# Kernel tuning notes

Hardware: AMD Instinct MI355X
Metric: run time of the kernel (lower is better)

## Reference

```python
import math
import numpy as np
import jax
import jax.numpy as jnp
from jax import lax

D_MODEL = 1024
BATCH = 2
SEQ = 8192
DEPTH = 2

CTX_LEN = 256
GRID_W = 64
N_EVEN = (DEPTH + 1) // 2
N_ODD = DEPTH // 2

SSD_HEADS = 16
SSD_HEAD_DIM = 64
SSD_WIDTH = SSD_HEADS * SSD_HEAD_DIM
SSD_GROUPS = 2
SSD_STATE = 128
SSD_CHUNK = 128
CONV_K = 5
CONV_CH = SSD_WIDTH + 2 * SSD_GROUPS * SSD_STATE

GLA_HEADS = 4
GLA_KEY_DIM = 128
GLA_VAL_DIM = 256
GLA_K = GLA_HEADS * GLA_KEY_DIM
GLA_V = GLA_HEADS * GLA_VAL_DIM
GLA_RANK = 16
GLA_GATE_NORMALIZER = 16.0
GLA_CHUNK = 64

E_SPLITS = (SSD_WIDTH, CONV_CH, 2 * SSD_HEADS, GLA_K, GLA_K, GLA_V, GLA_V, 2 * GLA_RANK)
E_IN = SSD_WIDTH + CONV_CH + 2 * SSD_HEADS + 2 * GLA_K + 2 * GLA_V + 2 * GLA_RANK
E_MIX = SSD_WIDTH + GLA_V

ATT_HEADS = 16
ATT_KV_HEADS = 4
ATT_GROUP = ATT_HEADS // ATT_KV_HEADS
ATT_HEAD_DIM = 128
ATT_W = ATT_HEADS * ATT_HEAD_DIM
ATT_KV_W = ATT_KV_HEADS * ATT_HEAD_DIM
WINDOW = 128
ATT_BLOCK = 128
ROPE_BASE = 10000.0
ROPE_FREQS = ATT_HEAD_DIM // 4
O_IN = 2 * ATT_KV_W + 2 * ATT_W
NORM_EPS = 1e-6


def rms_norm(t, g):
    tf = t.astype(jnp.float32)
    y = tf * lax.rsqrt(jnp.mean(tf * tf, axis=-1, keepdims=True) + NORM_EPS)
    return (y * g.astype(jnp.float32)).astype(t.dtype)


def split_cols(t, sizes):
    idx = np.cumsum(np.array(sizes))[:-1].tolist()
    return jnp.split(t, idx, axis=-1)


def _flip(t):
    return jnp.flip(t, axis=1)


def adaln(cvec, w, b):
    mod = (jnp.dot(jax.nn.silu(cvec), w) + b)[:, None, :]
    return jnp.split(mod, 3, axis=-1)


def centered_dwconv(t, w, b):
    half = (w.shape[0] - 1) // 2
    out = lax.conv_general_dilated(t, w.astype(t.dtype)[:, None, :], window_strides=(1,), padding=[(half, half)],
                                   dimension_numbers=('NWC', 'WIO', 'NWC'), feature_group_count=t.shape[-1])
    return out + b.astype(t.dtype)


def ssd_scan(xs, dt, a, bm, cm, init):
    bsz, seq, _, hd = xs.shape
    T = SSD_CHUNK
    nc = seq // T
    G, R, N = SSD_GROUPS, SSD_HEADS // SSD_GROUPS, SSD_STATE
    xdt = (xs * dt[..., None]).reshape(bsz, nc, T, G, R, hd)
    cs = jnp.cumsum((dt * a).reshape(bsz, nc, T, G, R), axis=2)
    bm = bm.reshape(bsz, nc, T, G, N)
    cm = cm.reshape(bsz, nc, T, G, N)
    incl = jnp.tril(jnp.ones((T, T), bool))[:, :, None, None]
    seg = jnp.exp(jnp.where(incl, cs[:, :, :, None] - cs[:, :, None, :], -jnp.inf))
    cb = jnp.einsum('bcign,bcjgn->bcijg', cm, bm)
    y_diag = jnp.einsum('bcijg,bcijgr,bcjgrp->bcigrp', cb, seg, xdt)
    u = jnp.einsum('bctgn,bctgr,bctgrp->bcgrpn', bm, jnp.exp(cs[:, :, -1:] - cs), xdt)
    chunk_decay = jnp.exp(cs[:, :, -1])

    def step(state, inp):
        d, uc = inp
        return d[..., None, None] * state + uc, state

    final, starts = lax.scan(step, init, (jnp.moveaxis(chunk_decay, 1, 0), jnp.moveaxis(u, 1, 0)))
    starts = jnp.moveaxis(starts, 0, 1)
    y_off = jnp.einsum('bcign,bcigr,bcgrpn->bcigrp', cm, jnp.exp(cs), starts)
    return (y_diag + y_off).reshape(bsz, seq, SSD_HEADS, hd), final


def ssd_mixer(z, xbc, dt_raw, conv_w, conv_b, dt_bias, a_log, d_skip, norm_g, init):
    bsz, seq, _ = z.shape
    xbc = jax.nn.silu(centered_dwconv(xbc, conv_w, conv_b))
    xs, bm, cm = split_cols(xbc, (SSD_WIDTH, SSD_GROUPS * SSD_STATE, SSD_GROUPS * SSD_STATE))
    xs = xs.reshape(bsz, seq, SSD_HEADS, SSD_HEAD_DIM)
    bm = bm.reshape(bsz, seq, SSD_GROUPS, SSD_STATE)
    cm = cm.reshape(bsz, seq, SSD_GROUPS, SSD_STATE)
    dt = jax.nn.softplus(dt_raw.reshape(bsz, seq, 2, SSD_HEADS) + dt_bias.astype(jnp.float32))
    a = -jnp.exp(a_log.astype(jnp.float32))
    y_f, fin_f = ssd_scan(xs, dt[:, :, 0], a[0], bm, cm, init[0])
    y_b, fin_b = ssd_scan(_flip(xs), _flip(dt[:, :, 1]), a[1], _flip(bm), _flip(cm), init[1])
    y = y_f + _flip(y_b) + d_skip.astype(jnp.float32)[:, None] * xs
    gsz = SSD_WIDTH // SSD_GROUPS
    y = y.reshape(bsz, seq, SSD_GROUPS, gsz) * jax.nn.silu(z).reshape(bsz, seq, SSD_GROUPS, gsz)
    y = rms_norm(y, norm_g.reshape(SSD_GROUPS, gsz))
    return y.reshape(bsz, seq, SSD_WIDTH), (fin_f, fin_b)


def gla_scan(q, k, v, lg, init):
    bsz, seq, nh, dk = q.shape
    dv = v.shape[-1]
    T = GLA_CHUNK
    nc = seq // T
    q = q.reshape(bsz, nc, T, nh, dk) * (dk ** -0.5)
    k = k.reshape(bsz, nc, T, nh, dk)
    v = v.reshape(bsz, nc, T, nh, dv)
    cs = jnp.cumsum(lg.reshape(bsz, nc, T, nh, dk), axis=2)
    q_dec = q * jnp.exp(cs)
    att = jnp.einsum('bcihd,bcjhd->bchij', q_dec, k * jnp.exp(-cs))
    att = jnp.where(jnp.tril(jnp.ones((T, T), bool)), att, 0.0)
    o_intra = jnp.einsum('bchij,bcjhe->bcihe', att, v)
    u = jnp.einsum('bcthd,bcthe->bchde', k * jnp.exp(cs[:, :, -1:] - cs), v)
    chunk_decay = jnp.exp(cs[:, :, -1])

    def step(state, inp):
        d, uc = inp
        return d[..., None] * state + uc, state

    final, starts = lax.scan(step, init, (jnp.moveaxis(chunk_decay, 1, 0), jnp.moveaxis(u, 1, 0)))
    starts = jnp.moveaxis(starts, 0, 1)
    o_inter = jnp.einsum('bcthd,bchde->bcthe', q_dec, starts)
    return (o_intra + o_inter).reshape(bsz, seq, nh, dv), final


def gla_mixer(q, k, v, g, g_lr, gate_w, gate_b, norm_g, init):
    bsz, seq, _ = q.shape
    lr = g_lr.reshape(bsz, seq, 2, GLA_RANK)
    logits = jnp.einsum('bldr,drk->bldk', lr, gate_w.astype(jnp.float32)) + gate_b.astype(jnp.float32)
    lg = (jax.nn.log_sigmoid(logits) / GLA_GATE_NORMALIZER).reshape(bsz, seq, 2, GLA_HEADS, GLA_KEY_DIM)
    qh = q.reshape(bsz, seq, GLA_HEADS, GLA_KEY_DIM)
    kh = k.reshape(bsz, seq, GLA_HEADS, GLA_KEY_DIM)
    vh = v.reshape(bsz, seq, GLA_HEADS, GLA_VAL_DIM)
    o_f, fin_f = gla_scan(qh, kh, vh, lg[:, :, 0], init[0])
    o_b, fin_b = gla_scan(_flip(qh), _flip(kh), _flip(vh), _flip(lg[:, :, 1]), init[1])
    o = rms_norm(o_f + _flip(o_b), norm_g.reshape(GLA_HEADS, GLA_VAL_DIM)).reshape(bsz, seq, GLA_V)
    return o * jax.nn.silu(g), (fin_f, fin_b)


def even_layer(x, xc, c, c_ctx, norm_g, mod_w, mod_b, w_in, conv_w, conv_b, dt_bias, a_log, d_skip,
               ssd_norm, gla_gate_w, gla_gate_b, gla_norm, w_out, update_ctx):
    f32 = jnp.float32

    def branch_inputs(stream, cvec):
        shift, scale, gate = adaln(cvec, mod_w, mod_b)
        h = rms_norm(stream, norm_g) * (1 + scale) + shift
        return [p.astype(f32) for p in split_cols(jnp.dot(h, w_in), E_SPLITS)], gate

    def mixers(parts, ssd_init, gla_init):
        z, xbc, dt_raw, q, k, v, g, g_lr = parts
        y_ssd, ssd_fin = ssd_mixer(z, xbc, dt_raw, conv_w, conv_b, dt_bias, a_log, d_skip, ssd_norm, ssd_init)
        y_gla, gla_fin = gla_mixer(q, k, v, g, g_lr, gla_gate_w, gla_gate_b, gla_norm, gla_init)
        return jnp.concatenate([y_ssd, y_gla], axis=-1), ssd_fin, gla_fin

    bsz = x.shape[0]
    ssd0 = jnp.zeros((bsz, SSD_GROUPS, SSD_HEADS // SSD_GROUPS, SSD_HEAD_DIM, SSD_STATE), f32)
    gla0 = jnp.zeros((bsz, GLA_HEADS, GLA_KEY_DIM, GLA_VAL_DIM), f32)
    ctx_parts, ctx_gate = branch_inputs(xc, c_ctx[None])
    y_c, ssd_fin, gla_fin = mixers(ctx_parts, (ssd0, ssd0), (gla0, gla0))
    lat_parts, lat_gate = branch_inputs(x, c)
    y, _, _ = mixers(lat_parts, ssd_fin, gla_fin)
    x = x + (lat_gate * jnp.dot(y, w_out)).astype(x.dtype)
    if update_ctx:
        xc = xc + (ctx_gate * jnp.dot(y_c, w_out)).astype(xc.dtype)
    return x, xc


def axial_rope_tables(seq):
    rows = seq // GRID_W
    row = jnp.repeat(jnp.arange(rows, dtype=jnp.float32), GRID_W)
    col = jnp.tile(jnp.arange(GRID_W, dtype=jnp.float32), rows)
    inv = 1.0 / (ROPE_BASE ** (jnp.arange(ROPE_FREQS, dtype=jnp.float32) / ROPE_FREQS))
    ang = jnp.stack([row[:, None] * inv, col[:, None] * inv], axis=1)
    return jnp.cos(ang), jnp.sin(ang)


def apply_axial_rope(t, cos, sin):
    bsz, seq, nh, dh = t.shape
    t = t.reshape(bsz, seq, nh, 2, 2, ROPE_FREQS)
    t1, t2 = t[..., 0, :], t[..., 1, :]
    cs = cos[None, :, None]
    sn = sin[None, :, None]
    return jnp.stack([t1 * cs - t2 * sn, t2 * cs + t1 * sn], axis=-2).reshape(bsz, seq, nh, dh)


def _heads(t, n):
    return t.reshape(t.shape[0], t.shape[1], n, ATT_HEAD_DIM)


def band_blocks(t, nb):
    tp = jnp.pad(t, ((0, 0), (ATT_BLOCK, ATT_BLOCK), (0, 0), (0, 0)))
    tp = tp.reshape(t.shape[0], nb + 2, ATT_BLOCK, t.shape[2], t.shape[3])
    return jnp.concatenate([tp[:, :-2], tp[:, 1:-1], tp[:, 2:]], axis=2)


def band_mask(nb, seq):
    qpos = jnp.arange(nb)[:, None] * ATT_BLOCK + jnp.arange(ATT_BLOCK)[None]
    kpos = (jnp.arange(nb)[:, None] - 1) * ATT_BLOCK + jnp.arange(3 * ATT_BLOCK)[None]
    inside = (kpos >= 0) & (kpos < seq)
    return (jnp.abs(qpos[:, :, None] - kpos[:, None, :]) <= WINDOW) & inside[:, None, :]


def attend_with_sink(qb, key_sets, sink):
    scores = []
    for k, _, mask in key_sets:
        spec = 'bnqhgd,bnkhd->bnhgqk' if k.ndim == 5 else 'bnqhgd,bkhd->bnhgqk'
        s = jnp.einsum(spec, qb, k)
        if mask is not None:
            s = jnp.where(mask[None, :, None, None], s, -jnp.inf)
        scores.append(s)
    sink_l = sink.reshape(ATT_KV_HEADS, ATT_GROUP)[None, None, :, :, None, None]
    m = sink_l
    for s in scores:
        m = jnp.maximum(m, jnp.max(s, axis=-1, keepdims=True))
    denom = jnp.exp(sink_l - m)[..., 0]
    out = 0.0
    for s, (_, v, _) in zip(scores, key_sets):
        p = jnp.exp(s - m)
        denom = denom + jnp.sum(p, axis=-1)
        spec = 'bnhgqk,bnkhd->bnqhgd' if v.ndim == 5 else 'bnhgqk,bkhd->bnqhgd'
        out = out + jnp.einsum(spec, p, v)
    return out / jnp.moveaxis(denom, -1, 2)[..., None]


def odd_layer(x, xc, c, c_ctx, norm_g, mod_w, mod_b, w_in, q_norm, k_norm, sink, w_out, update_ctx):
    f32 = jnp.float32
    bsz, seq, _ = x.shape
    n_ctx = xc.shape[1]
    scale = ATT_HEAD_DIM ** -0.5
# ... rest of the reference not shown
```

## Files before the change

### kernel.hip

```cpp
#include <hip/hip_runtime.h>
#include <hip/hip_cooperative_groups.h>
#include <stdint.h>
#include <math.h>
#include <cstdio>
namespace cg = cooperative_groups;
#ifndef PROBE_SKIP
#define PROBE_SKIP 0
#endif
#ifndef PROBE_MASK
#define PROBE_MASK 0u
#endif

typedef unsigned short bf16_t;
#define DEV __device__ __forceinline__

DEV float bf2f(bf16_t v) { return __uint_as_float(((unsigned)v) << 16); }
typedef float f32x2_t __attribute__((ext_vector_type(2))); typedef __bf16 bf16x2_t __attribute__((ext_vector_type(2)));
DEV unsigned pk2(float lo, float hi) { const f32x2_t v = {lo, hi}; const bf16x2_t b = __builtin_convertvector(v, bf16x2_t); return __builtin_bit_cast(unsigned, b); }
DEV bf16_t f2bf(float f) { return (bf16_t)(pk2(f, 0.f) & 0xffffu); }
DEV float fexp(float x) { return __builtin_amdgcn_exp2f(x * 1.4426950408889634f); }
DEV float siluf(float x) { return x / (1.f + fexp(-x)); }
DEV float silu_fast(float x) { return x * __builtin_amdgcn_rcpf(1.f + fexp(-x)); }
DEV float softplusf(float x) { return x > 20.f ? x : log1pf(fexp(x)); }
DEV float logsigmoidf(float x) { return fminf(x, 0.f) - log1pf(fexp(-fabsf(x))); }
// ... 70 lines not shown
    for (int ai = 0; ai < 2; ++ai)
#pragma unroll
        for (int m = 0; m < 4; ++m) { bf16_t* rowp = base + (size_t)(row0 + ai * HALF + m * 16) * ld + col0;
#pragma unroll
            for (int bj = 0; bj < 2; ++bj) { f32x4 v0 = acc[ai][bj][m][0], v1 = acc[ai][bj][m][1];
                if (act) { v0 = (f32x4){silu_e(v0[0]), silu_e(v0[1]), silu_e(v0[2]), silu_e(v0[3])}; v1 = (f32x4){silu_e(v1[0]), silu_e(v1[1]), silu_e(v1[2]), silu_e(v1[3])}; }
                u32x4 w; w.x = cvt_pk_bf16(v0[0], v0[1]); w.y = cvt_pk_bf16(v0[2], v0[3]); w.z = cvt_pk_bf16(v1[0], v1[1]); w.w = cvt_pk_bf16(v1[2], v1[3]);
                *(u32x4*)(rowp + bj * HALF) = w; } }
}
struct EpiProj0 {
    static constexpr bool PERM = true, AFTER_DRAIN = false;
    bf16_t *Y0, *XBC, *Q0, *K0, *V0; float* DTLR;
    __device__ __forceinline__ void operator()(const f32x4 (&acc)[2][2][4][2], const Unit& u, int wr, int wc, int fr, int fq) const {
        const int pn = u.pn;
        if (pn == 22) {
            if (wc < 2) { const int row0 = u.pm * BM + wr * 64 + fr;
#pragma unroll
                for (int ai = 0; ai < 2; ++ai)
#pragma unroll
                    for (int m = 0; m < 4; ++m) { float* rp = DTLR + (size_t)(row0 + ai * HALF + m * 16) * 64 + wc * 32 + 8 * fq; *(f32x4*)rp = acc[ai][0][m][0]; *(f32x4*)(rp + 4) = acc[ai][0][m][1]; } }
            return;
        }
        bf16_t* base; int ld, colt; bool act = false;
        if (pn < 8) { base = Y0; ld = 2048; colt = pn * 256; act = true; }
        else if (pn < 14) { base = XBC; ld = 1536; colt = (pn - 8) * 256; }
        else if (pn < 16) { base = Q0; ld = 512; colt = (pn - 14) * 256; }
        else if (pn < 18) { base = K0; ld = 512; colt = (pn - 16) * 256; }
        else { base = V0; ld = 1024; colt = (pn - 18) * 256; }
        store_unit_bf16(acc, base, ld, colt, act, u, wr, wc, fr, fq);
    }
};
struct EpiProj1 {
    static constexpr bool PERM = true, AFTER_DRAIN = false;
    bf16_t *K1, *V1, *Q1, *G1;
    __device__ __forceinline__ void operator()(const f32x4 (&acc)[2][2][4][2], const Unit& u, int wr, int wc, int fr, int fq) const {
        const int pn = u.pn; bf16_t* base; int ld, colt; bool act = false;
        if (pn < 2) { base = K1; ld = 512; colt = pn * 256; }
        else if (pn < 4) { base = V1; ld = 512; colt = (pn - 2) * 256; }
        else if (pn < 12) { base = Q1; ld = 2048; colt = (pn - 4) * 256; }
        else { base = G1; ld = 2048; colt = (pn - 12) * 256; act = true; }
        store_unit_bf16(acc, base, ld, colt, act, u, wr, wc, fr, fq);
    }
};
struct EpiResid {
    static constexpr bool PERM = false, AFTER_DRAIN = false;
    const float* res; float* out; const float* mod; bool do_store;
    __device__ __forceinline__ void operator()(const f32x4 (&acc)[2][2][4][2], const Unit& u, int wr, int wc, int fr, int fq) const {
        const int b = (u.pm * BM) / 8192; const float* gate = mod + b * 3072 + 2048;
        const int col0 = u.pn * BM + wc * 32 + 4 * fq;
        f32x4 gv[2][2];
#pragma unroll
        for (int bj = 0; bj < 2; ++bj)
#pragma unroll
            for (int n = 0; n < 2; ++n) gv[bj][n] = *(const f32x4*)(gate + col0 + bj * HALF + n * 16);
#pragma unroll
        for (int ai = 0; ai < 2; ++ai)
#pragma unroll
            for (int m = 0; m < 4; ++m) { const size_t off = (size_t)(u.pm * BM + ai * HALF + wr * 64 + m * 16 + fr) * 1024 + col0;
#pragma unroll
                for (int bj = 0; bj < 2; ++bj)
#pragma unroll
                    for (int n = 0; n < 2; ++n) { const f32x4 r = *(const f32x4*)(res + off + bj * HALF + n * 16); const f32x4 ov_ = r + gv[bj][n] * acc[ai][bj][m][n]; if (do_store) *(f32x4*)(out + off + bj * HALF + n * 16) = ov_; } }
    }
};
template <class Epi, class Sched, bool ALIGN_EPI = false, bool SP2 = false>
__device__ __forceinline__ void gemm_phase(PG8_LAS unsigned char* lds, const Gemm g, const Sched& S, const Epi& E) {
    const int tid = threadIdx.x, wid = __builtin_amdgcn_readfirstlane(tid >> 6), lane = tid & 63, wr = wid >> 2, wc = wid & 3, fr = lane & 15, fq = lane >> 4;
    const int K = g.K, nt = K / BK;
    unsigned voffA[2], voffB[2];
#pragma unroll
    for (int i = 0; i < 2; ++i) { int R, C; stage_rc(tid * 16 + i * 8192, R, C); const int Rb = Epi::PERM ? ((R & ~31) + perm32(R & 31)) : R;
        voffA[i] = (unsigned)(R * K + C) * 2u; voffB[i] = (unsigned)(Rb * K + C) * 2u; }
    const size_t kstep = (size_t)(BK * 2);
    const size_t hstep = (size_t)HALF * K * 2;
// ... 104 lines not shown
#undef PG8_WAIT_L
#undef PG8_BAR
#undef PG8_SCHED
}
}
#define LAS __attribute__((address_space(3)))
typedef unsigned v4u __attribute__((ext_vector_type(4)));
typedef float f32x4 __attribute__((ext_vector_type(4)));
typedef short bf16x8 __attribute__((ext_vector_type(8)));
#define LDS_WAIT() asm volatile("s_waitcnt lgkmcnt(0)" ::: "memory")
constexpr int NWAVES = 8;
constexpr int LDS_BYTES = 147456;
constexpr int MISC_OFF = 147456 - 128;

struct Params { const float* in[26]; float* out; unsigned char* ws; int ph_lo, ph_hi, rep, pad; };

DEV int virt_block() { const int G = (int)gridDim.x, b = (int)blockIdx.x; return (G % 8 == 0) ? (b % 8) * (G / 8) + b / 8 : b; }
DEV float wave_sum(float v) {
#pragma unroll
  for (int o = 1; o < 64; o <<= 1) v += __shfl_xor(v, o);
  return v;
}

DEV int w1_dest_row(int n) {
  if (n < 1024) return n;
  if (n < 2560) return 2048 + (n - 1024);
  if (n < 2592) return 5632 + (n - 2560);
  if (n < 3104) return 3584 + (n - 2592);
  if (n < 3616) return 4096 + (n - 3104);
  if (n < 4640) return 4608 + (n - 3616);
  if (n < 5664) return 1024 + (n - 4640);
  return n;
}
DEV void transpose_item(const float* W, int K, int N, int k0, int n0, bf16_t* WT, int drow0, LAS float* scr, int lane) {
#pragma unroll 8
  for (int i = 0; i < 32; ++i) { const int kk = 2 * i + (lane >> 5); scr[kk * 33 + (lane & 31)] = W[(size_t)(k0 + kk) * N + n0 + (lane & 31)]; }
  LDS_WAIT(); asm volatile("" ::: "memory");
  const int c = lane & 7;
#pragma unroll
  for (int j = 0; j < 4; ++j) { const int n = (lane >> 3) + 8 * j; const LAS float* s = scr + (8 * c) * 33 + n;
    v4u o; o.x = pk2(s[0 * 33], s[1 * 33]); o.y = pk2(s[2 * 33], s[3 * 33]); o.z = pk2(s[4 * 33], s[5 * 33]); o.w = pk2(s[6 * 33], s[7 * 33]);
    *(v4u*)(WT + (size_t)(drow0 + n) * K + k0 + 8 * c) = o; }
  LDS_WAIT(); asm volatile("" ::: "memory");
}
DEV void prologue_phase(const Params& p, LAS unsigned char* lds) {
  const int tid = threadIdx.x, lane = tid & 63, wave = tid >> 6;
  unsigned char* ws = p.ws;
  float* MOD = (float*)(ws + WS_MOD);
  {
    LAS float* sc = (LAS float*)lds;
    LAS float* part = (LAS float*)(lds + 12288);
    for (int i = tid; i < 3072; i += 512) { const int v = i >> 10, k = i & 1023; const float cv = v < 2 ? p.in[1][v * 1024 + k] : p.in[3][k]; sc[i] = siluf(cv); }
    __syncthreads();
    for (int task = blockIdx.x; task < 96; task += gridDim.x) {
      const int l = task / 48, n0 = (task % 48) * 64; const float* w = l ? p.in[19] : p.in[5]; const float* bb = l ? p.in[20] : p.in[6];
      const int col = tid & 63, ks = tid >> 6;
      float a0 = 0.f, a1 = 0.f, a2 = 0.f;
#pragma unroll 8
      for (int k = ks * 128; k < ks * 128 + 128; ++k) { const float wv = w[(size_t)k * 3072 + n0 + col]; a0 += sc[k] * wv; a1 += sc[1024 + k] * wv; a2 += sc[2048 + k] * wv; }
      part[(ks * 3 + 0) * 64 + col] = a0; part[(ks * 3 + 1) * 64 + col] = a1; part[(ks * 3 + 2) * 64 + col] = a2;
      __syncthreads();
      if (tid < 192) { const int v = tid >> 6; float s = bb[n0 + col];
#pragma unroll
        for (int q = 0; q < 8; ++q) s += part[(q * 3 + v) * 64 + col];
        MOD[(l * 3 + v) * 3072 + n0 + col] = s; }
      __syncthreads();
    }
  }
  if (blockIdx.x == gridDim.x - 1) { float* rope = (float*)(ws + WS_ROPE);
    for (int idx = tid; idx < 4096; idx += 512) { const int pos = idx >> 5, f = idx & 31; const float inv = 1.0f / powf(10000.f, (float)f / 32.f); const float ang = (float)pos * inv; rope[idx] = cosf(ang); rope[4096 + idx] = sinf(ang); } }
  { v4u* z = (v4u*)(ws + WS_W1T + (size_t)E_IN * 1024 * 2); const v4u zero = {0u, 0u, 0u, 0u};
    for (int i = blockIdx.x * 512 + tid; i < (E_INP - E_IN) * 1024 * 2 / 16; i += gridDim.x * 512) z[i] = zero; }
  __syncthreads();
  {
    LAS float* scr = (LAS float*)(lds + wave * 16384);
    const int gw = blockIdx.x * NWAVES + wave, NGW = gridDim.x * NWAVES;
    constexpr int I1 = 16 * 178;
    for (int it = gw; it < I1; it += NGW) { const int kb = it / 178, nb = it % 178; transpose_item(p.in[7], 1024, E_IN, 64 * kb, 32 * nb, (bf16_t*)(ws + WS_W1T), w1_dest_row(32 * nb), scr, lane); }
  }
}
DEV void late_weights(const Params& p, LAS unsigned char* lds, int vblock, int nvblocks) {
  const int lane = threadIdx.x & 63, wave = threadIdx.x >> 6; unsigned char* ws = p.ws;
  LAS float* scr = (LAS float*)(lds + wave * 16384);
  constexpr int I2 = 32 * 32, I3 = 16 * 160, I4 = 32 * 32;
  for (int it = vblock * NWAVES + wave; it < I2 + I3 + I4; it += nvblocks * NWAVES) {
    int r = it;
    if (r < I2) { const int kb = r / 32, nb = r % 32; transpose_item(p.in[17], 2048, 1024, 64 * kb, 32 * nb, (bf16_t*)(ws + WS_W2T), 32 * nb, scr, lane); continue; } r -= I2;
    if (r < I3) { const int kb = r / 160, nb = r % 160; transpose_item(p.in[21], 1024, O_IN, 64 * kb, 32 * nb, (bf16_t*)(ws + WS_W3T), 32 * nb, scr, lane); continue; } r -= I3;
    { const int kb = r / 32, nb = r % 32; transpose_item(p.in[25], 2048, 1024, 64 * kb, 32 * nb, (bf16_t*)(ws + WS_W4T), 32 * nb, scr, lane); }
  }
}
DEV void prep_phase(const float* xlat, const float* xctx, const float* g, const float* mod, bf16_t* H) {
  const int lane = threadIdx.x & 63, wave = threadIdx.x >> 6;
  for (int row = blockIdx.x * NWAVES + wave; row < MA; row += gridDim.x * NWAVES) {
    const float* src = row < ML ? xlat + (size_t)row * D : xctx + (size_t)(row - ML) * D;
    const float* m = mod + row_vec(row) * 3072;
    f32x4 v[4]; float ss = 0.f;
#pragma unroll
    for (int j = 0; j < 4; ++j) { v[j] = *(const f32x4*)(src + 4 * lane + 256 * j); ss += (v[j].x * v[j].x + v[j].y * v[j].y) + (v[j].z * v[j].z + v[j].w * v[j].w); }
    const float rstd = rsqrtf(wave_sum(ss) * (1.f / D) + EPS);
#pragma unroll
    for (int j = 0; j < 4; ++j) { const int k = 4 * lane + 256 * j;
      const f32x4 gg = *(const f32x4*)(g + k), sc = *(const f32x4*)(m + 1024 + k), sh = *(const f32x4*)(m + k);
      const f32x4 o = v[j] * rstd * gg * (sc + 1.f) + sh;
      *(unsigned long long*)(H + (size_t)row * D + k) = (unsigned long long)pk2(o.x, o.y) | ((unsigned long long)pk2(o.z, o.w) << 32); }
  }
}
template <class F> DEV void small_gemm(const bf16_t* A, int lda, const bf16_t* Bt, int ldb, int K, int Mrows, int Ncols, F f) {
  const int lane = threadIdx.x & 63, wid = threadIdx.x >> 6, mt = wid >> 2, nt = wid & 3, r = lane & 15, q = lane >> 4;
  const int ntn = Ncols / 64, ntasks = (Mrows / 32) * ntn;
  for (int task = blockIdx.x; task < ntasks; task += gridDim.x) {
    const int row0 = (task / ntn) * 32 + mt * 16, col0 = (task % ntn) * 64 + nt * 16;
    const bf16_t* ap = A + (size_t)(row0 + r) * lda + 8 * q; const bf16_t* bp = Bt + (size_t)(col0 + r) * ldb + 8 * q;
    f32x4 acc = {0.f, 0.f, 0.f, 0.f};
#pragma unroll 8
    for (int k = 0; k < K; k += 32) { const bf16x8 a = *(const bf16x8*)(ap + k), b = *(const bf16x8*)(bp + k); acc = __builtin_amdgcn_mfma_f32_16x16x32_bf16(a, b, acc, 0, 0, 0); }
#pragma unroll
    for (int j = 0; j < 4; ++j) f(row0 + q * 4 + j, col0 + r, acc[j]);
  }
}

// ... 34 lines not shown
#pragma unroll
          for (int e = 0; e < 8; ++e) { const float o = __shfl_xor(v[e], 4); v[e] = sgn ? (v[e] * cs[e] + o * sn[e]) : (v[e] * cs[e] - o * sn[e]); }
        }
        v4u ov; ov.x = pk2(v[0], v[1]); ov.y = pk2(v[2], v[3]); ov.z = pk2(v[4], v[5]); ov.w = pk2(v[6], v[7]);
        if (wr) { if (g == 0) *(v4u*)(K1 + (size_t)row * 512 + hl * 128 + d0) = ov; else *(v4u*)(Q1 + (size_t)row * 2048 + ((g - 1) * 4 + hl) * 128 + d0) = ov; }
      }
    }
  }
}
typedef short s16x4 __attribute__((ext_vector_type(4)));
DEV s16x4 tr_read(const LAS bf16_t* p) { return __builtin_bit_cast(s16x4, __builtin_amdgcn_ds_read_tr16_b64_v4i16((LAS s16x4*)p)); }
DEV void attn_phase(bf16_t* Q1, const bf16_t* K1, const bf16_t* V1, const bf16_t* G1, const float* sink, const float* qn, const float* kn, LAS unsigned char* lds, bool wr) {
  constexpr int KP = 136, VP = 144;
  LAS bf16_t* Ks = (LAS bf16_t*)lds;
  LAS bf16_t* Vs = (LAS bf16_t*)(lds + 2 * 64 * KP * 2);
  LAS float* dsc = (LAS float*)(lds + 2 * 64 * KP * 2 + 2 * 64 * VP * 2);
  const int tid = threadIdx.x, lane = tid & 63, wid = tid >> 6, r = lane & 15, Qd = lane >> 4;
  float mb;
  { float a = fmaxf(fabsf(qn[lane]), fabsf(qn[64 + lane])), b = fmaxf(fabsf(kn[lane]), fabsf(kn[64 + lane]));
#pragma unroll
    for (int o = 1; o < 64; o <<= 1) { a = fmaxf(a, __shfl_xor(a, o)); b = fmaxf(b, __shfl_xor(b, o)); }
    mb = a * b * 11.313708498984761f * 1.4426950408889634f; }
  for (int task = virt_block(); task < 1024; task += gridDim.x) {
    const int b = task >> 9, kvh = (task >> 7) & 3, qt = task & 127;
    const int hq = kvh * 4 + (wid >> 1), qoff = (wid & 1) * 32;
    const size_t qrow0 = (size_t)b * SEQ + qt * 64 + qoff;
    bf16x8 qf[2][4];
#pragma unroll
    for (int m = 0; m < 2; ++m)
#pragma unroll
      for (int ks = 0; ks < 4; ++ks) qf[m][ks] = *(const bf16x8*)(Q1 + (qrow0 + 16 * m + r) * 2048 + hq * 128 + ks * 32 + 8 * Qd);
    const int tlo = (2 - qt) > 0 ? (2 - qt) : 0, thi = (129 - qt) < 4 ? (129 - qt) : 4, nband = thi - tlo + 1, ntile = nband + 4;
    const int skey = tid >> 4, sch = tid & 15;
    v4u kreg[2], vreg[2];
#define TILE_ROW0(i) ((i) < nband ? (size_t)b * SEQ + (size_t)(qt - 2 + tlo + (i)) * 64 : (size_t)ML + b * CTXL + ((i) - nband) * 64)
#define LOAD_TILE(i) do { const size_t r0_ = TILE_ROW0(i); _Pragma("unroll") for (int h_ = 0; h_ < 2; ++h_) { const size_t go_ = (r0_ + skey + 32 * h_) * 512 + kvh * 128 + sch * 8; kreg[h_] = *(const v4u*)(K1 + go_); vreg[h_] = *(const v4u*)(V1 + go_); } } while (0)
#define STORE_TILE(buf) do { _Pragma("unroll") for (int h_ = 0; h_ < 2; ++h_) { *(LAS v4u*)(Ks + (buf) * 64 * KP + (skey + 32 * h_) * KP + sch * 8) = kreg[h_]; *(LAS v4u*)(Vs + (buf) * 64 * VP + (skey + 32 * h_) * VP + sch * 8) = vreg[h_]; } } while (0)
    LOAD_TILE(0);
    __syncthreads();
    STORE_TILE(0);
    __syncthreads();
    f32x4 o[2][8];
#pragma unroll
    for (int m = 0; m < 2; ++m)
#pragma unroll
      for (int n = 0; n < 8; ++n) o[m][n] = (f32x4){0.f, 0.f, 0.f, 0.f};
    float lsum[2] = {0.f, 0.f};
    for (int i = 0; i < ntile; ++i) {
      const int buf = i & 1;
      if (i + 1 < ntile) LOAD_TILE(i + 1);
      const int mtype = (i < nband) ? ((tlo + i) == 0 ? 1 : ((tlo + i) == 4 ? 2 : 0)) : 0;
      const LAS bf16_t* Kb = Ks + buf * 64 * KP; const LAS bf16_t* Vb = Vs + buf * 64 * VP;
      f32x4 s[4][2];
#pragma unroll
      for (int t = 0; t < 4; ++t) { s[t][0] = (f32x4){-mb, -mb, -mb, -mb}; s[t][1] = (f32x4){-mb, -mb, -mb, -mb}; }
#pragma unroll
      for (int ks = 0; ks < 4; ++ks)
#pragma unroll
        for (int t = 0; t < 4; ++t) { const bf16x8 kf = *(const LAS bf16x8*)(Kb + (16 * t + r) * KP + ks * 32 + 8 * Qd);
          s[t][0] = __builtin_amdgcn_mfma_f32_16x16x32_bf16(kf, qf[0][ks], s[t][0], 0, 0, 0);
          s[t][1] = __builtin_amdgcn_mfma_f32_16x16x32_bf16(kf, qf[1][ks], s[t][1], 0, 0, 0); }
      bf16x8 pa[2][2];
#pragma unroll
      for (int m = 0; m < 2; ++m) { const int qi = qoff + 16 * m + r;
#pragma unroll
        for (int t = 0; t < 4; ++t) {
          float pv[4];
#pragma unroll
          for (int j = 0; j < 4; ++j) { const int kj = 16 * t + 4 * Qd + j; float pj = __builtin_amdgcn_exp2f(s[t][m][j]);
            if (mtype != 0) { if (mtype == 1) pj = (kj >= qi) ? pj : 0.f; else pj = (kj <= qi) ? pj : 0.f; }
            pv[j] = pj; lsum[m] += pj; }
          const unsigned w0 = pk2(pv[0], pv[1]), w1 = pk2(pv[2], pv[3]);
          pa[m][t >> 1][(t & 1) * 4 + 0] = (short)(w0 & 0xffff); pa[m][t >> 1][(t & 1) * 4 + 1] = (short)(w0 >> 16);
          pa[m][t >> 1][(t & 1) * 4 + 2] = (short)(w1 & 0xffff); pa[m][t >> 1][(t & 1) * 4 + 3] = (short)(w1 >> 16); } }
#pragma unroll
      for (int k2 = 0; k2 < 2; ++k2)
#pragma unroll
        for (int n = 0; n < 8; ++n) {
          const s16x4 lo = tr_read(Vb + (32 * k2 + 4 * Qd + (r >> 2)) * VP + 16 * n + 4 * (r & 3));
          const s16x4 hi = tr_read(Vb + (32 * k2 + 16 + 4 * Qd + (r >> 2)) * VP + 16 * n + 4 * (r & 3));
          const bf16x8 vf = (bf16x8){lo[0], lo[1], lo[2], lo[3], hi[0], hi[1], hi[2], hi[3]};
          o[0][n] = __builtin_amdgcn_mfma_f32_16x16x32_bf16(pa[0][k2], vf, o[0][n], 0, 0, 0);
          o[1][n] = __builtin_amdgcn_mfma_f32_16x16x32_bf16(pa[1][k2], vf, o[1][n], 0, 0, 0); }
      if (i + 1 < ntile) STORE_TILE(buf ^ 1);
      __syncthreads();
    }
#undef TILE_ROW0
#undef LOAD_TILE
#undef STORE_TILE
    const float sk = __builtin_amdgcn_exp2f(sink[hq] * 1.4426950408889634f - mb);
#pragma unroll
    for (int m = 0; m < 2; ++m) { float l = lsum[m]; l += __shfl_xor(l, 16); l += __shfl_xor(l, 32); if (Qd == 0) dsc[wid * 32 + 16 * m + r] = 1.f / (l + sk); }
    LDS_WAIT(); asm volatile("" ::: "memory");
    { LAS bf16_t* stg = (LAS bf16_t*)lds + wid * 32 * 136;
#pragma unroll
      for (int m = 0; m < 2; ++m)
#pragma unroll
        for (int j = 0; j < 4; ++j) { const float inv = dsc[wid * 32 + 16 * m + 4 * Qd + j];
#pragma unroll
          for (int n = 0; n < 8; ++n) stg[(16 * m + 4 * Qd + j) * 136 + 16 * n + r] = f2bf(o[m][n][j] * inv); }
      LDS_WAIT(); asm volatile("" ::: "memory");
#pragma unroll
      for (int q = 0; q < 8; ++q) { const int c = lane + 64 * q, rowl = c >> 4, ch = c & 15; const size_t go = (qrow0 + rowl) * 2048 + hq * 128 + ch * 8;
        const v4u ov = *(const LAS v4u*)(stg + rowl * 136 + ch * 8), gv = *(const v4u*)(G1 + go);
        v4u w; w.x = pk2(__uint_as_float(ov.x << 16) * __uint_as_float(gv.x << 16), __uint_as_float(ov.x & 0xffff0000u) * __uint_as_float(gv.x & 0xffff0000u));
        w.y = pk2(__uint_as_float(ov.y << 16) * __uint_as_float(gv.y << 16), __uint_as_float(ov.y & 0xffff0000u) * __uint_as_float(gv.y & 0xffff0000u));
        w.z = pk2(__uint_as_float(ov.z << 16) * __uint_as_float(gv.z << 16), __uint_as_float(ov.z & 0xffff0000u) * __uint_as_float(gv.z & 0xffff0000u));
        w.w = pk2(__uint_as_float(ov.w << 16) * __uint_as_float(gv.w << 16), __uint_as_float(ov.w & 0xffff0000u) * __uint_as_float(gv.w & 0xffff0000u));
        if (wr) *(v4u*)(Q1 + go) = w; }
      LDS_WAIT(); asm volatile("" ::: "memory"); }
  }
}

constexpr size_t DO_SDT = 50 * MiB, DO_SCS = 53 * MiB;
constexpr size_t WS_SSQ = 237 * MiB;
DEV unsigned short bfbits(float f) { return f2bf(f); }
DEV void ssd_prep_phase(const bf16_t* XBC, const float* cw, const float* cb, bf16_t* XC, const float* DTLR, const float* dt_bias, const float* a_log, float* SDT, float* SCS, float* SDEC) {
// ... 540 lines not shown
  unsigned char* ws = p.ws;
  float* MOD = (float*)(ws + WS_MOD);
  bf16_t* H0 = (bf16_t*)p.out; float* X1 = p.out;
  const int lo = p.ph_lo, hi = p.ph_hi;
#define IN(k) (lo <= (k) && (k) < hi)
#define SEAM(k) do { if ((k) + 1 < hi) xcd_barrier(bar); } while (0)
#define PH(k, ...) if (IN(k)) { if ((PROBE_MASK >> (k)) & 1u) { const bool wr = (p.rep < 0); (void)wr; __VA_ARGS__; xcd_barrier(bar); } { const bool wr = true; (void)wr; __VA_ARGS__; } SEAM(k); }
  PH(0, prologue_phase(p, lds))
  PH(1, prep_phase(p.in[0], p.in[2], p.in[4], MOD, H0))
  PH(2, {
    pg8::Gemm g{H0, (const bf16_t*)(ws + WS_W1T), MA, E_INP, D}; pg8::StaticOrder S; S.init(MA, E_INP, gridDim.x, (int)blockIdx.x);
    pg8::EpiProj0 E{(bf16_t*)(ws + WS_Y0), (bf16_t*)(ws + WS_XBC), (bf16_t*)(ws + WS_Q0), (bf16_t*)(ws + WS_K0), (bf16_t*)(ws + WS_V0), (float*)(ws + WS_DTLR)};
    pg8::gemm_phase<pg8::EpiProj0, pg8::StaticOrder, true, true>(lds, g, S, E); })
  PH(3, ssd_prep_phase((const bf16_t*)(ws + WS_XBC), p.in[8], p.in[9], (bf16_t*)p.out, (const float*)(ws + WS_DTLR), p.in[10], p.in[11], (float*)((char*)p.out + DO_SDT), (float*)((char*)p.out + DO_SCS), (float*)(ws + WS_SDEC)))
  PH(4, { ssd_u_phase((const bf16_t*)p.out, (const float*)((char*)p.out + DO_SDT), (const float*)((char*)p.out + DO_SCS), (bf16_t*)(ws + WS_STATE), lds);
    { const int nbusy = (NCH * 4) % (int)gridDim.x, nfree = (int)gridDim.x - nbusy;
      const int vb_ = virt_block(); if (vb_ >= nbusy || nfree <= 0) { __syncthreads(); late_weights(p, lds, nfree > 0 ? vb_ - nbusy : vb_, nfree > 0 ? nfree : (int)gridDim.x); } } })
  PH(5, ssd_scan_phase((bf16_t*)(ws + WS_STATE), (const float*)(ws + WS_SDEC), wr))
  PH(6, { ssd_y_phase((const bf16_t*)p.out, (const float*)((char*)p.out + DO_SDT), (const float*)((char*)p.out + DO_SCS), (const bf16_t*)(ws + WS_STATE), p.in[12], (bf16_t*)(ws + WS_Y0), (float*)(ws + WS_SSQ), lds, wr);
    if (wr) gla_cs_phase((const float*)(ws + WS_DTLR), p.in[14], p.in[15], (h16_t*)ws, (h16_t*)p.out, (float*)(ws + WS_GDEC), lds, (unsigned*)(ws + WS_CTL) + CW_CSQ); })
  PH(8, gla_u_phase((const bf16_t*)(ws + WS_K0), (const bf16_t*)(ws + WS_V0), (const h16_t*)ws, (const h16_t*)p.out, (bf16_t*)(ws + WS_STATE), lds))
  PH(9, gla_scan_phase((bf16_t*)(ws + WS_STATE), (const float*)(ws + WS_GDEC), wr))
  PH(10, gla_o_phase((const bf16_t*)(ws + WS_Q0), (const bf16_t*)(ws + WS_K0), (const bf16_t*)(ws + WS_V0), (const h16_t*)ws, (const h16_t*)p.out, (const bf16_t*)(ws + WS_STATE), p.in[16], (const float*)(ws + WS_SSQ), p.in[13], (bf16_t*)(ws + WS_Y0), lds, wr))
  PH(11, {
    pg8::Gemm g{(const bf16_t*)(ws + WS_Y0), (const bf16_t*)(ws + WS_W2T), ML, D, 2048}; pg8::StaticOrder S; S.init(ML, D, gridDim.x, (int)blockIdx.x);
    pg8::EpiResid E{p.in[0], X1, MOD, true};
    pg8::gemm_phase<pg8::EpiResid, pg8::StaticOrder, true, true>(lds, g, S, E);
    const float* ctx = p.in[2]; float* XC1 = (float*)(ws + WS_XC1); const float* gate = MOD + 2 * 3072 + 2048;
    small_gemm((const bf16_t*)(ws + WS_Y0) + (size_t)ML * 2048, 2048, (const bf16_t*)(ws + WS_W2T), 2048, 2048, MC, D,
               [=](int m, int n, float v) { XC1[(size_t)m * D + n] = ctx[(size_t)m * D + n] + gate[n] * v; }); })
  PH(12, prep_phase(X1, (const float*)(ws + WS_XC1), p.in[18], MOD + 3 * 3072, (bf16_t*)(ws + WS_H1)))
  PH(13, {
    pg8::Gemm g{(const bf16_t*)(ws + WS_H1), (const bf16_t*)(ws + WS_W3T), ML, O_IN, D}; pg8::StaticOrder S; S.init(ML, O_IN, gridDim.x, (int)blockIdx.x);
    pg8::EpiProj1 E{(bf16_t*)(ws + WS_K1), (bf16_t*)(ws + WS_V1), (bf16_t*)(ws + WS_Q1), (bf16_t*)(ws + WS_G1)};
    pg8::gemm_phase<pg8::EpiProj1, pg8::StaticOrder, true, true>(lds, g, S, E);
    bf16_t* K1 = (bf16_t*)(ws + WS_K1); bf16_t* V1 = (bf16_t*)(ws + WS_V1);
    small_gemm((const bf16_t*)(ws + WS_H1) + (size_t)ML * D, D, (const bf16_t*)(ws + WS_W3T), D, D, MC, 1024,
               [=](int m, int n, float v) { if (n < 512) K1[(size_t)(ML + m) * 512 + n] = f2bf(v); else V1[(size_t)(ML + m) * 512 + (n - 512)] = f2bf(v); }); })
  PH(14, qknorm_phase((bf16_t*)(ws + WS_Q1), (bf16_t*)(ws + WS_K1), p.in[22], p.in[23], (const float*)(ws + WS_ROPE), wr))
  PH(15, attn_phase((bf16_t*)(ws + WS_Q1), (const bf16_t*)(ws + WS_K1), (const bf16_t*)(ws + WS_V1), (const bf16_t*)(ws + WS_G1), p.in[24], p.in[22], p.in[23], lds, wr))
  PH(16, {
    pg8::Gemm g{(const bf16_t*)(ws + WS_Q1), (const bf16_t*)(ws + WS_W4T), ML, D, 2048}; pg8::StaticOrder S; S.init(ML, D, gridDim.x, (int)blockIdx.x);
    pg8::EpiResid E{X1, p.out, MOD + 3 * 3072, wr};
    pg8::gemm_phase<pg8::EpiResid, pg8::StaticOrder, true, true>(lds, g, S, E); })
#undef PH
#undef IN
#undef SEAM
}
extern "C" void kernel_launch(void* const* d_in, const int* in_sizes, int n_in, void* d_out, int out_size, void* d_ws, size_t ws_size, hipStream_t stream) {
  static int grid_blocks = 0;
  if (!grid_blocks) {
    int dev = 0, cus = 0, per_cu = 0;
    hipGetDevice(&dev);
    hipDeviceGetAttribute(&cus, hipDeviceAttributeMultiprocessorCount, dev);
    hipFuncSetAttribute((const void*)mega, hipFuncAttributeMaxDynamicSharedMemorySize, LDS_BYTES);
    hipOccupancyMaxActiveBlocksPerMultiprocessor(&per_cu, (const void*)mega, NWAVES * 64, LDS_BYTES);
    if (per_cu < 1) { fprintf(stderr, "kernel_launch: occupancy query says %d blocks per CU\n", per_cu); per_cu = 1; }
    if (per_cu > 1) per_cu = 1;
    grid_blocks = cus * per_cu;
  }
  hipMemsetAsync((char*)d_ws + WS_CTL, 0, 64 * 1024, stream);
  Params base{};
  for (int i = 0; i < 26; ++i) base.in[i] = (const float*)d_in[i];
  base.out = (float*)d_out; base.ws = (unsigned char*)d_ws;
  auto launch = [&](int lo, int hi) {
    Params p = base; p.ph_lo = lo; p.ph_hi = hi; p.rep = (int)PROBE_MASK; void* args[] = {&p};
    hipError_t e = hipLaunchCooperativeKernel((const void*)mega, dim3(grid_blocks), dim3(NWAVES * 64), args, LDS_BYTES, stream);
    if (e != hipSuccess) fprintf(stderr, "cooperative launch failed: %s (grid %d)\n", hipGetErrorString(e), grid_blocks);
  };
  launch(0, 17);
}
```

Baseline: 1.187 ms.

## Fuse QK RMS-norm and RoPE into projection GEMM epilogue, drop qknorm phase

Removes the separate qknorm phase by computing the Q/K per-head RMS norm and rotary embedding inside the projection GEMM epilogue. The W3 transpose permutes the Q/K output columns so each wave's accumulator fragments hold complete rotary pairs. Row sums of squares are reduced across waves through LDS with a barrier. Context K rows produced by the small GEMM are normalized on the fly when attention loads its tiles. This saves a full read-modify-write pass over Q1/K1 and one grid sync, at the cost of heavier epilogue work and an LDS barrier inside the GEMM.

New measurement: 1.181 ms. About the same (-0.5%).

```diff
diff --git a/kernel.hip b/kernel.hip
--- a/kernel.hip
+++ b/kernel.hip
@@ -126,14 +126,43 @@
 };
 struct EpiProj1 {
     static constexpr bool PERM = true, AFTER_DRAIN = false;
-    bf16_t *K1, *V1, *Q1, *G1;
+    bf16_t *K1, *V1, *Q1, *G1; const float *qn, *kn, *rope; PG8_LAS float* part;
     __device__ __forceinline__ void operator()(const f32x4 (&acc)[2][2][4][2], const Unit& u, int wr, int wc, int fr, int fq) const {
         const int pn = u.pn; bf16_t* base; int ld, colt; bool act = false;
         if (pn < 2) { base = K1; ld = 512; colt = pn * 256; }
         else if (pn < 4) { base = V1; ld = 512; colt = (pn - 2) * 256; }
         else if (pn < 12) { base = Q1; ld = 2048; colt = (pn - 4) * 256; }
         else { base = G1; ld = 2048; colt = (pn - 12) * 256; act = true; }
-        store_unit_bf16(acc, base, ld, colt, act, u, wr, wc, fr, fq);
+        const bool isk = pn < 2, isq = pn >= 4 && pn < 12;
+        if (!(isk || isq)) { store_unit_bf16(acc, base, ld, colt, act, u, wr, wc, fr, fq); return; }
+#pragma unroll
+        for (int ai = 0; ai < 2; ++ai)
+#pragma unroll
+            for (int m = 0; m < 4; ++m)
+#pragma unroll
+                for (int bj = 0; bj < 2; ++bj) { const f32x4 x0 = acc[ai][bj][m][0], x1 = acc[ai][bj][m][1];
+                    float s = (x0[0] * x0[0] + x0[1] * x0[1]) + (x0[2] * x0[2] + x0[3] * x0[3]) + (x1[0] * x1[0] + x1[1] * x1[1]) + (x1[2] * x1[2] + x1[3] * x1[3]);
+                    s += __shfl_xor(s, 16); s += __shfl_xor(s, 32);
+                    if (fq == 0) part[(ai * HALF + wr * 64 + m * 16 + fr) * 8 + bj * 4 + wc] = s; }
+        asm volatile("s_waitcnt lgkmcnt(0)" ::: "memory"); __builtin_amdgcn_s_barrier(); asm volatile("" ::: "memory");
+        const int a = wc >> 1, f0 = 16 * (wc & 1) + 4 * fq;
+        const float* gn = (isq ? qn : kn) + a * 64 + f0;
+        const f32x4 g0 = *(const f32x4*)gn, g1 = *(const f32x4*)(gn + 32);
+        const float osc = isq ? 0.08838834764831845f * 1.4426950408889634f : 1.f;
+        const int col0 = colt + wc * 32 + 8 * fq;
+#pragma unroll
+        for (int ai = 0; ai < 2; ++ai)
+#pragma unroll
+            for (int m = 0; m < 4; ++m) { const int rowl = ai * HALF + wr * 64 + m * 16 + fr, row = u.pm * BM + rowl, t = row & 8191, pos = a ? (t & 63) : (t >> 6);
+                const f32x4 cs = *(const f32x4*)(rope + pos * 32 + f0), sn = *(const f32x4*)(rope + 4096 + pos * 32 + f0);
+                bf16_t* rowp = base + (size_t)row * ld + col0;
+#pragma unroll
+                for (int bj = 0; bj < 2; ++bj) { const f32x4 p4 = *(const PG8_LAS f32x4*)(part + rowl * 8 + bj * 4);
+                    const float rstd = __builtin_amdgcn_rsqf(((p4[0] + p4[1]) + (p4[2] + p4[3])) * (1.f / 128.f) + 1e-6f) * osc;
+                    const f32x4 t1 = acc[ai][bj][m][0] * g0 * rstd, t2 = acc[ai][bj][m][1] * g1 * rstd;
+                    const f32x4 o1 = t1 * cs - t2 * sn, o2 = t2 * cs + t1 * sn;
+                    u32x4 w; w.x = cvt_pk_bf16(o1[0], o1[1]); w.y = cvt_pk_bf16(o1[2], o1[3]); w.z = cvt_pk_bf16(o2[0], o2[1]); w.w = cvt_pk_bf16(o2[2], o2[3]);
+                    *(u32x4*)(rowp + bj * HALF) = w; } }
     }
 };
 struct EpiResid {
@@ -304,7 +333,8 @@
   if (n < 5664) return 1024 + (n - 4640);
   return n;
 }
-DEV void transpose_item(const float* W, int K, int N, int k0, int n0, bf16_t* WT, int drow0, LAS float* scr, int lane) {
+DEV int qk_pos(int d) { const int a = d >> 6, s = (d >> 5) & 1, f = d & 31; return 32 * (2 * a + (f >> 4)) + 8 * ((f >> 2) & 3) + 4 * s + (f & 3); }
+DEV void transpose_item(const float* W, int K, int N, int k0, int n0, bf16_t* WT, int drow0, LAS float* scr, int lane, int headbase = -1) {
 #pragma unroll 8
   for (int i = 0; i < 32; ++i) { const int kk = 2 * i + (lane >> 5); scr[kk * 33 + (lane & 31)] = W[(size_t)(k0 + kk) * N + n0 + (lane & 31)]; }
   LDS_WAIT(); asm volatile("" ::: "memory");
@@ -312,7 +342,8 @@
 #pragma unroll
   for (int j = 0; j < 4; ++j) { const int n = (lane >> 3) + 8 * j; const LAS float* s = scr + (8 * c) * 33 + n;
     v4u o; o.x = pk2(s[0 * 33], s[1 * 33]); o.y = pk2(s[2 * 33], s[3 * 33]); o.z = pk2(s[4 * 33], s[5 * 33]); o.w = pk2(s[6 * 33], s[7 * 33]);
-    *(v4u*)(WT + (size_t)(drow0 + n) * K + k0 + 8 * c) = o; }
+    const int drow = headbase >= 0 ? headbase + qk_pos((n0 & 127) + n) : drow0 + n;
+    *(v4u*)(WT + (size_t)drow * K + k0 + 8 * c) = o; }
   LDS_WAIT(); asm volatile("" ::: "memory");
 }
 DEV void prologue_phase(const Params& p, LAS unsigned char* lds) {
@@ -358,7 +389,8 @@
   for (int it = vblock * NWAVES + wave; it < I2 + I3 + I4; it += nvblocks * NWAVES) {
     int r = it;
     if (r < I2) { const int kb = r / 32, nb = r % 32; transpose_item(p.in[17], 2048, 1024, 64 * kb, 32 * nb, (bf16_t*)(ws + WS_W2T), 32 * nb, scr, lane); continue; } r -= I2;
-    if (r < I3) { const int kb = r / 160, nb = r % 160; transpose_item(p.in[21], 1024, O_IN, 64 * kb, 32 * nb, (bf16_t*)(ws + WS_W3T), 32 * nb, scr, lane); continue; } r -= I3;
+    if (r < I3) { const int kb = r / 160, nb = r % 160, n0 = 32 * nb; const bool qk = n0 < 512 || (n0 >= 1024 && n0 < 3072);
+      transpose_item(p.in[21], 1024, O_IN, 64 * kb, n0, (bf16_t*)(ws + WS_W3T), n0, scr, lane, qk ? (n0 & ~127) : -1); continue; } r -= I3;
     { const int kb = r / 32, nb = r % 32; transpose_item(p.in[25], 2048, 1024, 64 * kb, 32 * nb, (bf16_t*)(ws + WS_W4T), 32 * nb, scr, lane); }
   }
 }
@@ -459,13 +491,22 @@
       for (int ks = 0; ks < 4; ++ks) qf[m][ks] = *(const bf16x8*)(Q1 + (qrow0 + 16 * m + r) * 2048 + hq * 128 + ks * 32 + 8 * Qd);
     const int tlo = (2 - qt) > 0 ? (2 - qt) : 0, thi = (129 - qt) < 4 ? (129 - qt) : 4, nband = thi - tlo + 1, ntile = nband + 4;
     const int skey = tid >> 4, sch = tid & 15;
+    float gk[8];
+    { const int dA = ((sch >> 2) >> 1) * 64 + 16 * ((sch >> 2) & 1) + 4 * (sch & 3); const f32x4 ga = *(const f32x4*)(kn + dA), gb_ = *(const f32x4*)(kn + dA + 32);
+      gk[0] = ga.x; gk[1] = ga.y; gk[2] = ga.z; gk[3] = ga.w; gk[4] = gb_.x; gk[5] = gb_.y; gk[6] = gb_.z; gk[7] = gb_.w; }
     v4u kreg[2], vreg[2];
 #define TILE_ROW0(i) ((i) < nband ? (size_t)b * SEQ + (size_t)(qt - 2 + tlo + (i)) * 64 : (size_t)ML + b * CTXL + ((i) - nband) * 64)
 #define LOAD_TILE(i) do { const size_t r0_ = TILE_ROW0(i); _Pragma("unroll") for (int h_ = 0; h_ < 2; ++h_) { const size_t go_ = (r0_ + skey + 32 * h_) * 512 + kvh * 128 + sch * 8; kreg[h_] = *(const v4u*)(K1 + go_); vreg[h_] = *(const v4u*)(V1 + go_); } } while (0)
-#define STORE_TILE(buf) do { _Pragma("unroll") for (int h_ = 0; h_ < 2; ++h_) { *(LAS v4u*)(Ks + (buf) * 64 * KP + (skey + 32 * h_) * KP + sch * 8) = kreg[h_]; *(LAS v4u*)(Vs + (buf) * 64 * VP + (skey + 32 * h_) * VP + sch * 8) = vreg[h_]; } } while (0)
+#define STORE_TILE(buf, ti) do { const bool ctx_ = (ti) >= nband; _Pragma("unroll") for (int h_ = 0; h_ < 2; ++h_) { v4u kw_ = kreg[h_]; \
+      if (ctx_) { float v_[8] = {__uint_as_float(kw_.x << 16), __uint_as_float(kw_.x & 0xffff0000u), __uint_as_float(kw_.y << 16), __uint_as_float(kw_.y & 0xffff0000u), __uint_as_float(kw_.z << 16), __uint_as_float(kw_.z & 0xffff0000u), __uint_as_float(kw_.w << 16), __uint_as_float(kw_.w & 0xffff0000u)}; \
+        float ss_ = 0.f; _Pragma("unroll") for (int e_ = 0; e_ < 8; ++e_) ss_ += v_[e_] * v_[e_]; \
+        ss_ += __shfl_xor(ss_, 1); ss_ += __shfl_xor(ss_, 2); ss_ += __shfl_xor(ss_, 4); ss_ += __shfl_xor(ss_, 8); \
+        const float rs_ = rsqrtf(ss_ * (1.f / 128.f) + EPS); _Pragma("unroll") for (int e_ = 0; e_ < 8; ++e_) v_[e_] *= rs_ * gk[e_]; \
+        kw_.x = pk2(v_[0], v_[1]); kw_.y = pk2(v_[2], v_[3]); kw_.z = pk2(v_[4], v_[5]); kw_.w = pk2(v_[6], v_[7]); } \
+      *(LAS v4u*)(Ks + (buf) * 64 * KP + (skey + 32 * h_) * KP + sch * 8) = kw_; *(LAS v4u*)(Vs + (buf) * 64 * VP + (skey + 32 * h_) * VP + sch * 8) = vreg[h_]; } } while (0)
     LOAD_TILE(0);
     __syncthreads();
-    STORE_TILE(0);
+    STORE_TILE(0, 0);
     __syncthreads();
     f32x4 o[2][8];
 #pragma unroll
@@ -509,7 +550,7 @@
           const bf16x8 vf = (bf16x8){lo[0], lo[1], lo[2], lo[3], hi[0], hi[1], hi[2], hi[3]};
           o[0][n] = __builtin_amdgcn_mfma_f32_16x16x32_bf16(pa[0][k2], vf, o[0][n], 0, 0, 0);
           o[1][n] = __builtin_amdgcn_mfma_f32_16x16x32_bf16(pa[1][k2], vf, o[1][n], 0, 0, 0); }
-      if (i + 1 < ntile) STORE_TILE(buf ^ 1);
+      if (i + 1 < ntile) STORE_TILE(buf ^ 1, i + 1);
       __syncthreads();
     }
 #undef TILE_ROW0
@@ -1116,12 +1157,11 @@
   PH(12, prep_phase(X1, (const float*)(ws + WS_XC1), p.in[18], MOD + 3 * 3072, (bf16_t*)(ws + WS_H1)))
   PH(13, {
     pg8::Gemm g{(const bf16_t*)(ws + WS_H1), (const bf16_t*)(ws + WS_W3T), ML, O_IN, D}; pg8::StaticOrder S; S.init(ML, O_IN, gridDim.x, (int)blockIdx.x);
-    pg8::EpiProj1 E{(bf16_t*)(ws + WS_K1), (bf16_t*)(ws + WS_V1), (bf16_t*)(ws + WS_Q1), (bf16_t*)(ws + WS_G1)};
+    pg8::EpiProj1 E{(bf16_t*)(ws + WS_K1), (bf16_t*)(ws + WS_V1), (bf16_t*)(ws + WS_Q1), (bf16_t*)(ws + WS_G1), p.in[22], p.in[23], (const float*)(ws + WS_ROPE), (LAS float*)(lds + 131072)};
     pg8::gemm_phase<pg8::EpiProj1, pg8::StaticOrder, true, true>(lds, g, S, E);
     bf16_t* K1 = (bf16_t*)(ws + WS_K1); bf16_t* V1 = (bf16_t*)(ws + WS_V1);
     small_gemm((const bf16_t*)(ws + WS_H1) + (size_t)ML * D, D, (const bf16_t*)(ws + WS_W3T), D, D, MC, 1024,
                [=](int m, int n, float v) { if (n < 512) K1[(size_t)(ML + m) * 512 + n] = f2bf(v); else V1[(size_t)(ML + m) * 512 + (n - 512)] = f2bf(v); }); })
-  PH(14, qknorm_phase((bf16_t*)(ws + WS_Q1), (bf16_t*)(ws + WS_K1), p.in[22], p.in[23], (const float*)(ws + WS_ROPE), wr))
   PH(15, attn_phase((bf16_t*)(ws + WS_Q1), (const bf16_t*)(ws + WS_K1), (const bf16_t*)(ws + WS_V1), (const bf16_t*)(ws + WS_G1), p.in[24], p.in[22], p.in[23], lds, wr))
   PH(16, {
     pg8::Gemm g{(const bf16_t*)(ws + WS_Q1), (const bf16_t*)(ws + WS_W4T), ML, D, 2048}; pg8::StaticOrder S; S.init(ML, D, gridDim.x, (int)blockIdx.x);
```
